# Kernel optimization log

Hardware: AMD Instinct MI355X
Metric: run time of the kernel (lower is better)

The kernel has to match this reference:

```python
import jax, jax.numpy as jnp
from jax import lax

D_MODEL = 1024
BATCH = 16
SEQ = 2048
DEPTH = 1

GRID_W = 64
CTX_LEN = 256
EPS = 1e-6
N_MOD = 9
D_FF = 2816
HEAD_DIM = 64
N_Q_HEADS = 8
N_KV_HEADS = 2
GROUP = N_Q_HEADS // N_KV_HEADS
ATT_WIDTH = N_Q_HEADS * HEAD_DIM
KV_WIDTH = N_KV_HEADS * HEAD_DIM
Q_BLOCK = 128
ROPE_THETA = 10000.0
ROPE_PAIRS = HEAD_DIM // 4
ATT_SCALE = HEAD_DIM ** -0.5
HG_HEADS = 4
HG_DK = 128
HG_DV = 128
HG_WIDTH = HG_HEADS * HG_DK
HG_VWIDTH = HG_HEADS * HG_DV
HG_SCALE = HG_DK ** -0.5
CHUNK = 64
IN_SPLITS = (ATT_WIDTH, KV_WIDTH, KV_WIDTH, HG_WIDTH, HG_VWIDTH, HG_WIDTH, HG_WIDTH, HG_VWIDTH, D_MODEL, D_MODEL)
D_IN = sum(IN_SPLITS)


def rms_norm(x, gain):
    xf = x.astype(jnp.float32)
    y = xf * lax.rsqrt(jnp.mean(xf * xf, axis=-1, keepdims=True) + EPS)
    return (y * gain.astype(jnp.float32)).astype(x.dtype)


def modulation(cvec, w_mod_l, b_mod_l):
    m = jax.nn.silu(cvec) @ w_mod_l + b_mod_l
    return jnp.split(m[:, None, :], N_MOD, axis=-1)


def pre(h, g_pre, shift, scale):
    return rms_norm(h, g_pre) * (1.0 + scale) + shift


def post(y, g_post, gate):
    return gate * rms_norm(y, g_post)


def swiglu(u, w_gate, w_up, w_down):
    return (jax.nn.silu(u @ w_gate) * (u @ w_up)) @ w_down


def heads(a, d):
    return a.reshape(*a.shape[:-1], -1, d)


def split_in(p):
    out, start = [], 0
    for size in IN_SPLITS:
        out.append(p[..., start:start + size])
        start += size
    return out


def axial_rope(rows):
    row = jnp.repeat(jnp.arange(rows, dtype=jnp.float32), GRID_W)
    col = jnp.tile(jnp.arange(GRID_W, dtype=jnp.float32), rows)
    inv_freq = ROPE_THETA ** (-jnp.arange(ROPE_PAIRS, dtype=jnp.float32) / ROPE_PAIRS)
    ang_r = row[:, None] * inv_freq
    ang_c = col[:, None] * inv_freq
    ang = jnp.concatenate([ang_r, ang_r, ang_c, ang_c], axis=-1)
    return jnp.cos(ang), jnp.sin(ang)


def apply_rope(x, cos, sin):
    xa = x.reshape(*x.shape[:-1], 2, 2, ROPE_PAIRS)
    rot = jnp.stack([-xa[..., 1, :], xa[..., 0, :]], axis=-2).reshape(x.shape)
    return x * cos[:, None, :].astype(x.dtype) + rot * sin[:, None, :].astype(x.dtype)


def gqa_softmax(q, k, v):
    s = jnp.einsum('bqkgd,bskd->bkgqs', q, k).astype(jnp.float32) * ATT_SCALE
    p = jax.nn.softmax(s, axis=-1).astype(v.dtype)
    return jnp.einsum('bkgqs,bskd->bqkgd', p, v)


def latent_attention(q, k, v, k_ctx, v_ctx):
    bsz, t = q.shape[:2]
    k_all = jnp.concatenate([k, k_ctx], axis=1)
    v_all = jnp.concatenate([v, v_ctx], axis=1)
    nb = t // Q_BLOCK
    qb = jnp.moveaxis(q.reshape(bsz, nb, Q_BLOCK, N_KV_HEADS, GROUP, HEAD_DIM), 1, 0)
    o = lax.map(lambda qi: gqa_softmax(qi, k_all, v_all), qb)
    return jnp.moveaxis(o, 0, 1).reshape(bsz, t, ATT_WIDTH)


def att_kv(p, k_gain, cos=None, sin=None):
    k = rms_norm(heads(p[1], HEAD_DIM), k_gain)
    if cos is not None:
        k = apply_rope(k, cos, sin)
    return k, heads(p[2], HEAD_DIM)


def att_q(p, q_gain, cos=None, sin=None):
    q = rms_norm(heads(p[0], HEAD_DIM), q_gain)
    if cos is not None:
        q = apply_rope(q, cos, sin)
    return q.reshape(*q.shape[:2], N_KV_HEADS, GROUP, HEAD_DIM)


def forget_gate(f_raw, lb):
    lbh = lb.reshape(HG_HEADS, HG_DK)
    f = lbh + (1.0 - lbh) * jax.nn.sigmoid(heads(f_raw, HG_DK).astype(jnp.float32))
    return 1.0 - f, jnp.log(f)


def chunk_states(k, v, g, s0):
    bsz, t, h, dk = k.shape
    n = t // CHUNK
    kc = k.reshape(bsz, n, CHUNK, h, dk)
    vc = v.reshape(bsz, n, CHUNK, h, -1)
    b = jnp.cumsum(g.reshape(bsz, n, CHUNK, h, dk), axis=2)
    b_last = b[:, :, -1]
    ds = jnp.einsum('bnshk,bnshv->bnhkv', kc * jnp.exp(b_last[:, :, None] - b), vc)

    def step(s, inp):
        ds_n, dec_n = inp
        return dec_n[..., None] * s + ds_n, s

    s_fin, s_prev = lax.scan(step, s0, (jnp.moveaxis(ds, 1, 0), jnp.moveaxis(jnp.exp(b_last), 1, 0)))
    return jnp.moveaxis(s_prev, 0, 1), s_fin, b


def chunk_output(q, k, v, b, s_prev):
    bsz, t, h, dk = q.shape
    n = t // CHUNK
    qc = q.reshape(bsz, n, CHUNK, h, dk)
    kc = k.reshape(bsz, n, CHUNK, h, dk)
    vc = v.reshape(bsz, n, CHUNK, h, -1)
    b_mid = b[:, :, CHUNK // 2 - 1:CHUNK // 2]
    s = jnp.einsum('bnchk,bnshk->bnhcs', qc * jnp.exp(b - b_mid), kc * jnp.exp(b_mid - b))
    s = jnp.where(jnp.tril(jnp.ones((CHUNK, CHUNK), dtype=bool)), s, 0.0)
    o = (jnp.einsum('bnhcs,bnshv->bnchv', s, vc)
         + jnp.einsum('bnchk,bnhkv->bnchv', qc * jnp.exp(b), s_prev))
    return o.reshape(bsz, t, h, -1)


def hgrn_direction(q_x, v_x, f_x, q_c, v_c, f_c, lb):
    k_x, g_x = forget_gate(f_x, lb)
    k_c, g_c = forget_gate(f_c, lb)
    s0 = jnp.zeros((v_c.shape[0], HG_HEADS, HG_DK, HG_DV), jnp.float32)
    sp_c, sf_c, b_c = chunk_states(k_c, v_c, g_c, s0)
    sp_x, _, b_x = chunk_states(k_x, v_x, g_x, sf_c)
    o_x = chunk_output(q_x, k_x, v_x, b_x, sp_x)
    o_c = chunk_output(q_c, k_c, v_c, b_c, sp_c) if q_c is not None else None
    return o_x, o_c


def hg_query(p):
    return jax.nn.silu(heads(p[3], HG_DK).astype(jnp.float32)) * HG_SCALE


def hg_out(o, g_raw, hg_gain, dtype):
    o = rms_norm(o, hg_gain) * jax.nn.silu(heads(g_raw, HG_DV).astype(jnp.float32))
    return o.reshape(*o.shape[:2], HG_VWIDTH).astype(dtype)


def rev(a):
    return jnp.flip(a, axis=1)


def hgrn_branch(px, pc, lb_l, hg_gain, with_ctx):
    q_x = hg_query(px)
    v_x = heads(px[4], HG_DV).astype(jnp.float32)
    v_c = heads(pc[4], HG_DV).astype(jnp.float32)
    q_c = hg_query(pc) if with_ctx else None
    of_x, of_c = hgrn_direction(q_x, v_x, px[5], q_c, v_c, pc[5], lb_l[0])
    ob_x, ob_c = hgrn_direction(rev(q_x), rev(v_x), rev(px[6]),
                                rev(q_c) if with_ctx else None, rev(v_c), rev(pc[6]), lb_l[1])
    o_x = hg_out(of_x + rev(ob_x), px[7], hg_gain, px[7].dtype)
    o_c = hg_out(of_c + rev(ob_c), pc[7], hg_gain, pc[7].dtype) if with_ctx else None
    return o_x, o_c


def merge(p, o_att, o_hg, w_att_out_l, w_hg_out_l, w_o_l):
    y = jax.nn.sigmoid(p[8]) * (o_att @ w_att_out_l) + jax.nn.sigmoid(p[9]) * (o_hg @ w_hg_out_l)
    return y @ w_o_l


def token_mixer(ux, uc, cos, sin, w_in_l, q_gain, k_gain, lb_l, hg_gain,
                w_att_out_l, w_hg_out_l, w_o_l, with_ctx):
    px = split_in(ux @ w_in_l)
    pc = split_in(uc @ w_in_l)
    k_x, v_x = att_kv(px, k_gain, cos, sin)
    k_c, v_c = att_kv(pc, k_gain)
    o_att_x = latent_attention(att_q(px, q_gain, cos, sin), k_x, v_x, k_c, v_c)
    o_hg_x, o_hg_c = hgrn_branch(px, pc, lb_l, hg_gain, with_ctx)
    y_x = merge(px, o_att_x, o_hg_x, w_att_out_l, w_hg_out_l, w_o_l)
    y_c = None
    if with_ctx:
        q_c = att_q(pc, q_gain)
        o_att_c = gqa_softmax(q_c, k_c, v_c).reshape(*uc.shape[:2], ATT_WIDTH)
        y_c = merge(pc, o_att_c, o_hg_c, w_att_out_l, w_hg_out_l, w_o_l)
    return y_x, y_c


def setup_inputs(seed: int = 0) -> dict:
    key = jax.random.key(seed)
    ks = jax.random.split(key, 20)
    nrm = lambda k, shape, s: jax.random.normal(k, shape, jnp.float32) * s
    gain = lambda k, shape: 1.0 + 0.02 * jax.random.normal(k, shape, jnp.float32)
    return {
        "x": nrm(ks[0], (BATCH, SEQ, D_MODEL), 1.0),
        "c": nrm(ks[1], (BATCH, D_MODEL), 1.0),
        "ctx": nrm(ks[2], (BATCH, CTX_LEN, D_MODEL), 1.0),
        "c_ctx": nrm(ks[3], (D_MODEL,), 1.0),
        "w_mod": nrm(ks[4], (DEPTH, D_MODEL, N_MOD * D_MODEL), 0.5 * D_MODEL ** -0.5),
        "b_mod": nrm(ks[5], (DEPTH, N_MOD * D_MODEL), 0.02),
        "norm_pre": gain(ks[6], (DEPTH, 3, D_MODEL)),
        "norm_post": gain(ks[7], (DEPTH, 3, D_MODEL)),
        "ffn_w_gate": nrm(ks[8], (DEPTH, 2, D_MODEL, D_FF), D_MODEL ** -0.5),
        "ffn_w_up": nrm(ks[9], (DEPTH, 2, D_MODEL, D_FF), D_MODEL ** -0.5),
        "ffn_w_down": nrm(ks[10], (DEPTH, 2, D_FF, D_MODEL), D_FF ** -0.5),
        "w_in": nrm(ks[11], (DEPTH, D_MODEL, D_IN), D_MODEL ** -0.5),
        "q_norm": gain(ks[12], (DEPTH, HEAD_DIM)),
        "k_norm": gain(ks[13], (DEPTH, HEAD_DIM)),
        "hg_lower_bound": nrm(ks[14], (2, DEPTH + 1, HG_WIDTH), 0.1),
        "hg_norm": gain(ks[15], (DEPTH, HG_DV)),
        "w_att_out": nrm(ks[16], (DEPTH, ATT_WIDTH, D_MODEL), ATT_WIDTH ** -0.5),
        "w_hg_out": nrm(ks[17], (DEPTH, HG_VWIDTH, D_MODEL), HG_VWIDTH ** -0.5),
        "w_o": nrm(ks[18], (DEPTH, D_MODEL, D_MODEL), D_MODEL ** -0.5),
    }


def reference(x, c, ctx, c_ctx, w_mod, b_mod, norm_pre, norm_post, ffn_w_gate, ffn_w_up, ffn_w_down,
              w_in, q_norm, k_norm, hg_lower_bound, hg_norm, w_att_out, w_hg_out, w_o):
    t = x.shape[1]
    rows = t // GRID_W
    cos, sin = axial_rope(rows)
    lb_all = jnp.cumsum(jax.nn.softmax(hg_lower_bound.astype(jnp.float32), axis=1), axis=1)
    h_c = ctx
    for l in range(DEPTH):
        last = l == DEPTH - 1
        mx = modulation(c, w_mod[l], b_mod[l])
        mc = modulation(c_ctx[None, :], w_mod[l], b_mod[l])
        ffn1 = lambda h, m: 0.5 * post(swiglu(pre(h, norm_pre[l, 0], m[0], m[1]), ffn_w_gate[l, 0],
                                              ffn_w_up[l, 0], ffn_w_down[l, 0]), norm_post[l, 0], m[2])
        x = x + ffn1(x, mx)
        h_c = h_c + ffn1(h_c, mc)
        ux = pre(x, norm_pre[l, 1], mx[3], mx[4])
        uc = pre(h_c, norm_pre[l, 1], mc[3], mc[4])
        y_x, y_c = token_mixer(ux, uc, cos, sin, w_in[l], q_norm[l], k_norm[l], lb_all[:, l], hg_norm[l],
                               w_att_out[l], w_hg_out[l], w_o[l], with_ctx=not last)
        x = x + post(y_x, norm_post[l, 1], mx[5])
        ffn2 = lambda h, m: 0.5 * post(swiglu(pre(h, norm_pre[l, 2], m[6], m[7]), ffn_w_gate[l, 1],
                                              ffn_w_up[l, 1], ffn_w_down[l, 1]), norm_post[l, 2], m[8])
        if not last:
            h_c = h_c + post(y_c, norm_post[l, 1], mc[5])
            h_c = h_c + ffn2(h_c, mc)
        x = x + ffn2(x, mx)
    return x
```

## Files before the change

### kernel.hip

```cpp
#include <hip/hip_runtime.h>
#include <hip/hip_cooperative_groups.h>
#include <cstdio>
#include <cstdint>
namespace cg = cooperative_groups;
__device__ __forceinline__ int opaque_tid() { int t; asm volatile("v_mov_b32 %0, %1" : "=v"(t) : "v"((int)threadIdx.x)); return t; }
namespace pg8 {
#define PG8_LAS __attribute__((address_space(3)))
typedef unsigned short bf16_t;
typedef short bf16x8 __attribute__((ext_vector_type(8)));
typedef float f32x4 __attribute__((ext_vector_type(4)));
typedef unsigned u32x4 __attribute__((ext_vector_type(4)));
constexpr int BM = 256, BK = 64, HALF = 128, HTB = HALF * BK * 2  , STAGE_BYTES = 8 * HTB, NXCD = 8, WGM = 8;

__host__ __device__ __forceinline__ int lds_byte(int r, int c) { const int st = (r >> 4) * 2 + (c >> 5), rr = r & 15, cc = c & 31, ob = rr * 64 + cc * 2; return st * 1024 + (ob ^ (((ob >> 9) & 1) << 5)); }
__host__ __device__ __forceinline__ void stage_rc(int b, int& R, int& C) { const int st = b / 1024, sb = b % 1024, swz = sb ^ (((sb >> 9) & 1) << 5); R = (st >> 1) * 16 + swz / 64; C = (st & 1) * 32 + (swz % 64) / 2; }
__host__ __device__ __forceinline__ int perm32(int rho) { const int n = rho >> 4, i = rho & 15; return 8 * (i >> 2) + 4 * n + (i & 3); }

struct Unit { int pm, pn; };
struct Gemm { const bf16_t* A; const bf16_t* Bt; int M, N, K; };

struct StaticOrder {
    int nM, nN, nwg, G, c;
    __host__ __device__ void init(int M, int N, int G_, int c_) { nM = M / BM; nN = N / BM; nwg = nM * nN; G = G_; c = c_; }
    __host__ __device__ bool next(int i, Unit& u) const {
// ... 61 lines not shown
    }
    for (;;) {
        const bool has_next = S.next(ui + 1, nxt);
        const char* nA = has_next ? (const char*)g.A + (size_t)nxt.pm * tstep : cA; const char* nB = has_next ? (const char*)g.Bt + (size_t)nxt.pn * tstep : cB;
        for (int t = 0; t < nt; t += 2) {
            const bool last = (t == nt - 2);
            if constexpr (Epi::HAS_MID) { if (t == (nt >> 1)) E.mid(acc, cur, wr, wc, fr, fq); }
            const char* a1 = cA + (size_t)(t + 1) * kstep;
            const char* a2 = last ? nA : cA + (size_t)(t + 2) * kstep; const char* b2 = last ? nB : cB + (size_t)(t + 2) * kstep;
            const char* a3 = a2 + kstep; const char* b3 = b2 + kstep;
            if (last && has_next) S.a_ready(nxt);
            if constexpr (SP2) {
            PG8_LDB(B0, 0, 0); PG8_LDB(B1, 0, 1); PG8_SCHED; PG8_LDA(At, 0, 0); PG8_STAGE(PG8_SA(1, 1), a1 + hstep, voffA);
            PG8_WAIT_V(8); PG8_WAIT_L(0); PG8_BAR; PG8_MMA(0, 0, At, B0); PG8_MMA(0, 1, At, B1); PG8_BAR; PG8_SCHED;
            PG8_LDA(At, 0, 1); PG8_STAGE(PG8_SB(0, 0), b2, voffB); PG8_STAGE(PG8_SB(0, 1), b2 + hstep, voffB); PG8_STAGE(PG8_SA(0, 0), a2, voffA);
            PG8_WAIT_V(8); PG8_WAIT_L(0); PG8_BAR; PG8_MMA(1, 0, At, B0); PG8_MMA(1, 1, At, B1); PG8_BAR; PG8_SCHED;
            PG8_LDB(B0, 1, 0); PG8_LDB(B1, 1, 1); PG8_SCHED; PG8_LDA(At, 1, 0); PG8_STAGE(PG8_SA(0, 1), a2 + hstep, voffA);
            PG8_WAIT_V(8); PG8_WAIT_L(0); PG8_BAR; PG8_MMA(0, 0, At, B0); PG8_MMA(0, 1, At, B1); PG8_BAR; PG8_SCHED;
            PG8_LDA(At, 1, 1); PG8_STAGE(PG8_SB(1, 0), b3, voffB); PG8_STAGE(PG8_SB(1, 1), b3 + hstep, voffB); PG8_STAGE(PG8_SA(1, 0), a3, voffA);
            PG8_WAIT_V(8); PG8_WAIT_L(0); PG8_BAR; PG8_MMA(1, 0, At, B0); PG8_MMA(1, 1, At, B1); PG8_BAR; PG8_SCHED;
            } else {
            PG8_LDB(B0, 0, 0); PG8_SCHED; PG8_LDA(At, 0, 0); PG8_STAGE(PG8_SA(1, 1), a1 + hstep, voffA);
            PG8_WAIT_L(8); PG8_BAR; PG8_WAIT_L(0); PG8_MMA(0, 0, At, B0); PG8_BAR; PG8_SCHED;
            PG8_LDB(B1, 0, 1); PG8_STAGE(PG8_SB(0, 0), b2, voffB);
            PG8_BAR; PG8_WAIT_L(0); PG8_MMA(0, 1, At, B1); PG8_BAR;
            PG8_LDA(At, 0, 1); PG8_STAGE(PG8_SA(0, 0), a2, voffA);
            PG8_BAR; PG8_WAIT_L(0); PG8_MMA(1, 0, At, B0); PG8_BAR; PG8_SCHED;
            PG8_STAGE(PG8_SB(0, 1), b2 + hstep, voffB);
            PG8_WAIT_V(6); PG8_BAR; PG8_MMA(1, 1, At, B1); PG8_BAR;
            PG8_LDB(B0, 1, 0); PG8_SCHED; PG8_LDA(At, 1, 0); PG8_STAGE(PG8_SA(0, 1), a2 + hstep, voffA);
            PG8_WAIT_L(8); PG8_BAR; PG8_WAIT_L(0); PG8_MMA(0, 0, At, B0); PG8_BAR; PG8_SCHED;
            PG8_LDB(B1, 1, 1); PG8_STAGE(PG8_SB(1, 0), b3, voffB);
            PG8_BAR; PG8_WAIT_L(0); PG8_MMA(0, 1, At, B1); PG8_BAR;
            PG8_LDA(At, 1, 1); PG8_STAGE(PG8_SA(1, 0), a3, voffA);
            PG8_BAR; PG8_WAIT_L(0); PG8_MMA(1, 0, At, B0); PG8_BAR; PG8_SCHED;
            PG8_STAGE(PG8_SB(1, 1), b3 + hstep, voffB);
            PG8_WAIT_V(6); PG8_BAR; PG8_MMA(1, 1, At, B1); PG8_BAR;
            }
        }
        if constexpr (ALIGN_EPI) { if (wr == 0) PG8_BAR; }
        if constexpr (!Epi::AFTER_DRAIN) { E(acc, cur, wr, wc, fr, fq); S.done(cur); }
        if (!has_next) break;
#pragma unroll
        for (int a = 0; a < 2; ++a)
#pragma unroll
            for (int b = 0; b < 2; ++b)
#pragma unroll
                for (int m = 0; m < 4; ++m)
#pragma unroll
                    for (int n = 0; n < 2; ++n) acc[a][b][m][n] = (f32x4){0.f, 0.f, 0.f, 0.f};
        cur = nxt; cA = nA; cB = nB; ++ui;
        if constexpr (ALIGN_EPI) { if (wr == 1) PG8_BAR; }
    }
    PG8_WAIT_V(0);
    if constexpr (!ALIGN_EPI) { if (wr == 0) PG8_BAR; }
    PG8_BAR;
    if constexpr (Epi::AFTER_DRAIN) { E.fused(acc, cur, wr, wc, fr, fq, lds, wid, lane); S.done(cur); }
#undef PG8_SA
#undef PG8_SB
#undef PG8_STAGE
#undef PG8_LDA
#undef PG8_LDB
#undef PG8_MMA
#undef PG8_WAIT_V
#undef PG8_WAIT_L
#undef PG8_BAR
#undef PG8_SCHED
}
}

#define LAS __attribute__((address_space(3)))
typedef unsigned short bf16_t;
typedef short bf16x8 __attribute__((ext_vector_type(8)));
typedef float f32x4 __attribute__((ext_vector_type(4)));
typedef float f32x16 __attribute__((ext_vector_type(16)));
typedef unsigned u32x4 __attribute__((ext_vector_type(4)));
typedef unsigned u32x2 __attribute__((ext_vector_type(2)));
using pg8::Unit;

constexpr int D = 1024, NB = 16, SEQ = 2048, CTXL = 256, TL = NB * SEQ, TC = NB * CTXL, TT = TL + TC, DFF = 2816, DIN = 5376, NMOD = 9;
constexpr int PW = 4608, PCW = 1536, NKEY = SEQ + CTXL;
constexpr float EPS = 1e-6f;
constexpr int NTHREADS = 512;
constexpr int LDS_BYTES = 131072 + 1024;
constexpr int MISC_OFF = 131072;

constexpr size_t MiB = 1048576;
constexpr size_t WS_MOD = 0;
constexpr size_t WS_LB = 768 * 1024;
constexpr size_t WS_ROPE = 800 * 1024;
constexpr size_t WS_CTL = 900 * 1024;
constexpr size_t WS_WIN = 1 * MiB;
constexpr size_t WS_WAO = WS_WIN + 11010048;
constexpr size_t WS_WHO = WS_WAO + 1 * MiB;
constexpr size_t WS_WO = WS_WHO + 1 * MiB;
constexpr size_t WS_FW = WS_WO + 2 * MiB;
constexpr size_t WS_U = 32 * MiB;
constexpr size_t WS_BIG = 104 * MiB;
constexpr size_t WS_Y = WS_BIG + 198 * MiB;
constexpr size_t WS_Q = 392 * MiB;
constexpr size_t WS_K = 424 * MiB;
constexpr size_t WS_VT = 433 * MiB;
constexpr size_t WS_OHF = 442 * MiB;
constexpr size_t WS_OHB = 474 * MiB;
constexpr size_t WS_END = 506 * MiB;
static_assert(WS_FW + 11534336 + 5767168 <= WS_U, "ws map");
static_assert(WS_WIN + 11010048 == WS_WAO, "ws map");

typedef float f32x2_t __attribute__((ext_vector_type(2)));
typedef __bf16 bf16x2_t __attribute__((ext_vector_type(2)));
__device__ __forceinline__ unsigned pk2(float lo, float hi) { const f32x2_t v = {lo, hi}; const bf16x2_t b = __builtin_convertvector(v, bf16x2_t); return __builtin_bit_cast(unsigned, b); }
__device__ __forceinline__ float bflo(unsigned u) { return __uint_as_float(u << 16); }
__device__ __forceinline__ float bfhi(unsigned u) { return __uint_as_float(u & 0xffff0000u); }
__device__ __forceinline__ float sigmoidf_(float x) { return __builtin_amdgcn_rcpf(1.0f + __builtin_amdgcn_exp2f(-1.4426950408889634f * x)); }
__device__ __forceinline__ float siluf_(float x) { return x * sigmoidf_(x); }
__device__ __forceinline__ unsigned pkh2(float lo, float hi) {
    const unsigned a = (unsigned)__builtin_bit_cast(unsigned short, (_Float16)lo), b = (unsigned)__builtin_bit_cast(unsigned short, (_Float16)hi);
    return a | (b << 16);
}
__device__ __forceinline__ float hlo(unsigned u) { return (float)__builtin_bit_cast(_Float16, (unsigned short)(u & 0xffffu)); }
__device__ __forceinline__ float hhi(unsigned u) { return (float)__builtin_bit_cast(_Float16, (unsigned short)(u >> 16)); }
__device__ __forceinline__ float wave_sum(float v) {
#pragma unroll
    for (int o = 32; o >= 1; o >>= 1) v += __shfl_xor(v, o);
    return v;
}


struct Params {
    const float* in[19];
    float* out;
    unsigned char* ws;
};

__device__ __forceinline__ int map_row(int mode, int n) {
    if (mode == 1) { if (n < 768) { const int tile = n >> 8, w = n & 255, wcq = w >> 6, rem = w & 63, bj = rem >> 5, i = rem & 31; return (tile << 8) + (bj << 7) + (wcq << 5) + i; } return n; }
    if (mode == 2) return ((n >> 7) << 8) + (n & 127);
    if (mode == 3) return ((n >> 7) << 8) + 128 + (n & 127);
    return n;
}
__device__ __forceinline__ void transpose_tile(const float* __restrict__ src, int K, int N, bf16_t* __restrict__ dst, int ld, int mode, int tk, int tn, LAS float* scr) {
    const int tid = opaque_tid();
#pragma unroll
    for (int p = 0; p < 8; ++p) { const int kr = p * 8 + (tid >> 6), nc = tid & 63; scr[nc * 65 + kr] = src[(size_t)(tk * 64 + kr) * N + tn * 64 + nc]; }
    __syncthreads();
    { const int n = tid >> 3, ch = tid & 7; const int nm = map_row(mode, tn * 64 + n);
      float v[8];
#pragma unroll
      for (int j = 0; j < 8; ++j) v[j] = scr[n * 65 + ch * 8 + j];
      u32x4 w; w.x = pk2(v[0], v[1]); w.y = pk2(v[2], v[3]); w.z = pk2(v[4], v[5]); w.w = pk2(v[6], v[7]);
      *(u32x4*)(dst + (size_t)nm * ld + tk * 64 + ch * 8) = w; }
    __syncthreads();
}
struct TJob { const float* src; int K, N; bf16_t* dst; int mode; int ld, koff; };
__device__ __forceinline__ TJob get_job(const Params& p, int set, int j) {
    unsigned char* ws = p.ws;
    if (set == 0) {
        switch (j) {
            case 0: return TJob{p.in[11], D, DIN, (bf16_t*)(ws + WS_WIN), 1, D, 0};
            case 1: return TJob{p.in[8], D, DFF, (bf16_t*)(ws + WS_FW), 2, D, 0};
            case 2: return TJob{p.in[9], D, DFF, (bf16_t*)(ws + WS_FW), 3, D, 0};
            case 3: return TJob{p.in[10], DFF, D, (bf16_t*)(ws + WS_FW + 11534336), 0, DFF, 0};
            case 4: return TJob{p.in[16], 512, D, (bf16_t*)(ws + WS_WAO), 0, 1024, 0};
            case 5: return TJob{p.in[17], 512, D, (bf16_t*)(ws + WS_WAO), 0, 1024, 512};
            default: return TJob{p.in[18], D, D, (bf16_t*)(ws + WS_WO), 0, D, 0};
        }
    }
    switch (j) {
// ... 416 lines not shown
__device__ __forceinline__ void attn_phase(unsigned* ctl, const bf16_t* __restrict__ Kn, const bf16_t* __restrict__ Vt, const bf16_t* __restrict__ QO, bf16_t* __restrict__ OM, LAS unsigned char* lds) {
    volatile LAS unsigned* bc = (volatile LAS unsigned*)(lds + MISC_OFF);
    const int tid = opaque_tid(), wave = tid >> 6, lane = tid & 63, r32 = lane & 31, hh = lane >> 5;
    const int srow = tid >> 3, sch = tid & 7;
    const int kwoff = srow * AK_PITCH + sch * 16, vwoff = AK_BYTES + srow * AV_PITCH + sch * 16;
    const int kroff = r32 * AK_PITCH + 16 * hh, vroff = AK_BYTES + r32 * AV_PITCH + 8 * hh;
    constexpr int NT = NKEY / 64;
    __syncthreads();
    if (tid == 0) bc[0] = atomicAdd(ctl, 1u);
    __syncthreads();
    unsigned cur = bc[0];
    if (cur >= 1024u) return;
    bf16x8 qf[4];
    {
        const int g = cur & 3, qb = (cur >> 2) & 7, bk = cur >> 5, b = bk >> 1, kvh = bk & 1, h = kvh * 4 + g;
        const size_t tok = (size_t)b * SEQ + qb * 256 + wave * 32 + r32;
#pragma unroll
        for (int s = 0; s < 4; ++s) qf[s] = *(const bf16x8*)(QO + tok * 512 + h * 64 + 16 * s + 8 * hh);
        const bf16_t* Kb = Kn + (size_t)bk * NKEY * 64; const bf16_t* Vb = Vt + (size_t)bk * 64 * NKEY;
#pragma unroll
        for (int sb = 0; sb < 2; ++sb) {
            const u32x4 kr = *(const u32x4*)(Kb + (size_t)(sb * 64 + srow) * 64 + sch * 8);
            const u32x4 vr = *(const u32x4*)(Vb + (size_t)srow * NKEY + sb * 64 + sch * 8);
            *(LAS u32x4*)(lds + sb * ATILE_BYTES + kwoff) = kr;
            LAS u32x2* vp = (LAS u32x2*)(lds + sb * ATILE_BYTES + vwoff); vp[0] = (u32x2){vr.x, vr.y}; vp[1] = (u32x2){vr.z, vr.w};
        }
    }
    __syncthreads();
    int bufc = 0, bufn = ATILE_BYTES, bufw = 2 * ATILE_BYTES;
    int par = 1;
    for (;;) {
        const int g = cur & 3, qb = (cur >> 2) & 7, bk = cur >> 5, b = bk >> 1, kvh = bk & 1, h = kvh * 4 + g;
        const size_t tok = (size_t)b * SEQ + qb * 256 + wave * 32 + r32;
        const bf16_t* Kb = Kn + (size_t)bk * NKEY * 64; const bf16_t* Vb = Vt + (size_t)bk * 64 * NKEY;
        const bf16_t* Kbn = Kb; const bf16_t* Vbn = Vb;
        unsigned nxt = 0xffffffffu;
        bf16x8 qn[4];
#pragma unroll
        for (int s = 0; s < 4; ++s) qn[s] = qf[s];
        f32x16 o[2];
#pragma unroll
        for (int i = 0; i < 16; ++i) { o[0][i] = 0.f; o[1][i] = 0.f; }
        float mrun = -1e30f, lrun = 0.f;
        f32x16 sc[2];
#pragma unroll
        for (int kb = 0; kb < 2; ++kb) {
#pragma unroll
            for (int i = 0; i < 16; ++i) sc[kb][i] = 0.f;
#pragma unroll
            for (int ks = 0; ks < 4; ++ks) { const bf16x8 a = *(const LAS bf16x8*)(lds + bufc + kroff + 32 * kb * AK_PITCH + 32 * ks);
                sc[kb] = __builtin_amdgcn_mfma_f32_32x32x16_bf16(a, qf[ks], sc[kb], 0, 0, 0); }
        }
        f32x16 sd[2];
        for (int t = 0; t < NT; t += 2) {
            if (t == NT - 8) { if (tid == 0) bc[par] = atomicAdd(ctl, 1u); }
            if (t == NT - 4) {
                nxt = bc[par];
                if (nxt < 1024u) {
                    const int gn = nxt & 3, qbn = (nxt >> 2) & 7, bkn = nxt >> 5, bn = bkn >> 1, hn = (bkn & 1) * 4 + gn;
                    Kbn = Kn + (size_t)bkn * NKEY * 64; Vbn = Vt + (size_t)bkn * 64 * NKEY;
                    const size_t tokn = (size_t)bn * SEQ + qbn * 256 + wave * 32 + r32;
#pragma unroll
                    for (int s = 0; s < 4; ++s) qn[s] = *(const bf16x8*)(QO + tokn * 512 + hn * 64 + 16 * s + 8 * hh);
                }
            }
            ATT_TILE(t, sc, sd);
            ATT_TILE(t + 1, sd, sc);
        }
        const float l = lrun + __shfl_xor(lrun, 32); const float inv = 1.0f / l;
#pragma unroll
        for (int db = 0; db < 2; ++db)
#pragma unroll
            for (int g4 = 0; g4 < 4; ++g4) {
                u32x2 w; w.x = pk2(o[db][4 * g4] * inv, o[db][4 * g4 + 1] * inv); w.y = pk2(o[db][4 * g4 + 2] * inv, o[db][4 * g4 + 3] * inv);
                *(u32x2*)(OM + tok * 1024 + h * 64 + 32 * db + 8 * g4 + 4 * hh) = w;
            }
        if (nxt >= 1024u) break;
        cur = nxt; par ^= 1;
#pragma unroll
        for (int s = 0; s < 4; ++s) qf[s] = qn[s];
    }
}

constexpr int HQ1 = 0, HK1 = 17408, HQH = 34816, HKT = 52224, HVT = 68608, HAI = 84992, HTOT = 94208, HEL = 102400;
constexpr int HP = 272;
__device__ __forceinline__ int swz128(int row, int s) { return row * 128 + (((((s >> 3) ^ (row >> 3) ^ (row >> 1)) & 7)) << 4) + (s & 7) * 2; }
__device__ __forceinline__ void hgrn_item(int item, const bf16_t* __restrict__ P, const bf16_t* __restrict__ Pc, bf16_t* __restrict__ OHF, bf16_t* __restrict__ OHB, LAS unsigned char* lds) {
    const int dir = item & 1, head = (item >> 1) & 3, b = item >> 3;
    const int tid = opaque_tid(), w = tid >> 6, lane = tid & 63, l15 = lane & 15, q4 = lane >> 4;
    const int cgi = tid & 31, sg = tid >> 5;
    const int sp = tid >> 4, vg = tid & 15;
    bf16_t* Oout = dir ? OHB : OHF;
    f32x4 S[8];
#pragma unroll
    for (int i = 0; i < 8; ++i) S[i] = (f32x4){0.f, 0.f, 0.f, 0.f};
#define HG_LOAD(NC) do { const int n_ = (NC); const bool ic_ = n_ < 4; const int nn_ = ic_ ? n_ : n_ - 4; \
        _Pragma("unroll") for (int st = 0; st < 4; ++st) { const int pos = 64 * nn_ + 4 * sg + st; \
            if (ic_) { const int tk = dir ? (CTXL - 1 - pos) : pos; const bf16_t* rp = Pc + (size_t)(b * CTXL + tk) * PCW; \
                kraw[st] = *(const u32x2*)(rp + 512 + dir * 512 + head * 128 + 4 * cgi); qraw[st] = (u32x2){0u, 0u}; } \
            else { const int tk = dir ? (SEQ - 1 - pos) : pos; const bf16_t* rp = P + (size_t)(b * SEQ + tk) * PW; \
                kraw[st] = *(const u32x2*)(rp + 1024 + dir * 512 + head * 128 + 4 * cgi); qraw[st] = *(const u32x2*)(rp + head * 128 + 4 * cgi); } } \
        _Pragma("unroll") for (int e = 0; e < 2; ++e) { const int pos = 64 * nn_ + 2 * sp + e; \
            if (ic_) { const int tk = dir ? (CTXL - 1 - pos) : pos; vraw[e] = *(const u32x4*)(Pc + (size_t)(b * CTXL + tk) * PCW + head * 128 + 8 * vg); } \
            else { const int tk = dir ? (SEQ - 1 - pos) : pos; vraw[e] = *(const u32x4*)(P + (size_t)(b * SEQ + tk) * PW + 512 + head * 128 + 8 * vg); } } } while (0)
    u32x2 kraw[4], qraw[4]; u32x4 vraw[2];
    HG_LOAD(0);
    for (int n = 0; n < 36; ++n) {
        const bool isctx = n < 4; const int nn = isctx ? n : n - 4;
        f32x4 kv[4], El[4];
#pragma unroll
        for (int st = 0; st < 4; ++st) {
            kv[st] = (f32x4){hlo(kraw[st].x), hhi(kraw[st].x), hlo(kraw[st].y), hhi(kraw[st].y)};
            const f32x4 f = 1.0f - kv[st];
            El[st] = (st == 0) ? f : El[st - 1] * f;
        }
        *(LAS f32x4*)(lds + HTOT + (sg * 128 + 4 * cgi) * 4) = El[3];
        __syncthreads();
        f32x4 pre = (f32x4){1.f, 1.f, 1.f, 1.f}, mypre = pre, emid = pre;
#pragma unroll
        for (int s2 = 0; s2 < 16; ++s2) {
            const f32x4 tv = *(const LAS f32x4*)(lds + HTOT + (s2 * 128 + 4 * cgi) * 4);
            if (s2 == sg) mypre = pre;
            pre *= tv;
            if (s2 == 7) emid = pre;
        }
        const f32x4 elast = pre;
        f32x4 remid; remid[0] = __frcp_rn(emid[0]); remid[1] = __frcp_rn(emid[1]); remid[2] = __frcp_rn(emid[2]); remid[3] = __frcp_rn(emid[3]);
        f32x4 kh[4], Rv[4];
        { const f32x4 E3 = mypre * El[3];
          Rv[3][0] = __builtin_amdgcn_rcpf(E3[0]); Rv[3][1] = __builtin_amdgcn_rcpf(E3[1]); Rv[3][2] = __builtin_amdgcn_rcpf(E3[2]); Rv[3][3] = __builtin_amdgcn_rcpf(E3[3]);
          Rv[2] = Rv[3] * (1.0f - kv[3]); Rv[1] = Rv[2] * (1.0f - kv[2]); Rv[0] = Rv[1] * (1.0f - kv[1]); }
#pragma unroll
        for (int st = 0; st < 4; ++st) {
            const f32x4 E = mypre * El[st];
            const f32x4 R = Rv[st];
            const f32x4 kr = kv[st] * R;
            kh[st] = kr * elast;
            if (!isctx) {
                const f32x4 qv = (f32x4){bflo(qraw[st].x), bfhi(qraw[st].x), bflo(qraw[st].y), bfhi(qraw[st].y)};
                const f32x4 qe = qv * E, q1 = qe * remid, k1 = kr * emid;
                const int off = (4 * sg + st) * HP + 8 * cgi;
                *(LAS u32x2*)(lds + HQH + off) = (u32x2){pk2(qe[0], qe[1]), pk2(qe[2], qe[3])};
                *(LAS u32x2*)(lds + HQ1 + off) = (u32x2){pk2(q1[0], q1[1]), pk2(q1[2], q1[3])};
                *(LAS u32x2*)(lds + HK1 + off) = (u32x2){pk2(k1[0], k1[1]), pk2(k1[2], k1[3])};
            }
        }
#pragma unroll
        for (int i = 0; i < 4; ++i) {
            const int ch = 4 * cgi + i;
            *(LAS u32x2*)(lds + HKT + swz128(ch, 4 * sg)) = (u32x2){pk2(kh[0][i], kh[1][i]), pk2(kh[2][i], kh[3][i])};
        }
        if (sg == 0) *(LAS f32x4*)(lds + HEL + 16 * cgi) = elast;
        {
            const unsigned a[4] = {vraw[0].x, vraw[0].y, vraw[0].z, vraw[0].w}, c2[4] = {vraw[1].x, vraw[1].y, vraw[1].z, vraw[1].w};
#pragma unroll
            for (int i = 0; i < 4; ++i) {
                const unsigned lo = (a[i] & 0xffffu) | (c2[i] << 16), hi = (a[i] >> 16) | (c2[i] & 0xffff0000u);
                *(LAS unsigned*)(lds + HVT + swz128(8 * vg + 2 * i, 2 * sp)) = lo;
                *(LAS unsigned*)(lds + HVT + swz128(8 * vg + 2 * i + 1, 2 * sp)) = hi;
            }
        }
        if (n + 1 < 36) HG_LOAD(n + 1);
        __syncthreads();
        f32x4 O[4];
#pragma unroll
        for (int i = 0; i < 4; ++i) O[i] = (f32x4){0.f, 0.f, 0.f, 0.f};
        if (!isctx) {
#pragma unroll
            for (int tt = 0; tt < 2; ++tt) {
                const int tl = 2 * w + tt, st_ = tl >> 2, ct = tl & 3;
                f32x4 c4 = (f32x4){0.f, 0.f, 0.f, 0.f};
                if (st_ <= ct) {
#pragma unroll
                    for (int ks = 0; ks < 4; ++ks) {
                        const bf16x8 a = *(const LAS bf16x8*)(lds + HK1 + (16 * st_ + l15) * HP + (32 * ks + 8 * q4) * 2);
                        const bf16x8 bb = *(const LAS bf16x8*)(lds + HQ1 + (16 * ct + l15) * HP + (32 * ks + 8 * q4) * 2);
                        c4 = __builtin_amdgcn_mfma_f32_16x16x32_bf16(a, bb, c4, 0, 0, 0);
                    }
                    const int cc = 16 * ct + l15, s0 = 16 * st_ + 4 * q4;
#pragma unroll
                    for (int j = 0; j < 4; ++j) if (s0 + j > cc) c4[j] = 0.f;
                }
                *(LAS u32x2*)(lds + HAI + (16 * ct + l15) * 144 + (16 * st_ + 4 * q4) * 2) = (u32x2){pk2(c4[0], c4[1]), pk2(c4[2], c4[3])};
            }
#pragma unroll
            for (int ks = 0; ks < 4; ++ks) {
                const f32x4 s0 = S[2 * ks], s1 = S[2 * ks + 1];
                const bf16x8 a = __builtin_bit_cast(bf16x8, (u32x4){pk2(s0[0], s0[1]), pk2(s0[2], s0[3]), pk2(s1[0], s1[1]), pk2(s1[2], s1[3])});
#pragma unroll
                for (int ct = 0; ct < 4; ++ct) {
                    LAS unsigned char* qp = lds + HQH + (16 * ct + l15) * HP + (32 * ks + 4 * q4) * 2;
                    const u32x2 lo = *(const LAS u32x2*)qp, hi = *(const LAS u32x2*)(qp + 32);
                    const bf16x8 bb = __builtin_bit_cast(bf16x8, (u32x4){lo.x, lo.y, hi.x, hi.y});
                    O[ct] = __builtin_amdgcn_mfma_f32_16x16x32_bf16(a, bb, O[ct], 0, 0, 0);
                }
            }
            __syncthreads();
#pragma unroll
            for (int ks = 0; ks < 2; ++ks) {
                const bf16x8 a = *(const LAS bf16x8*)(lds + HVT + swz128(16 * w + l15, 32 * ks + 8 * q4));
#pragma unroll
                for (int ct = 0; ct < 4; ++ct) {
                    const bf16x8 bb = *(const LAS bf16x8*)(lds + HAI + (16 * ct + l15) * 144 + (32 * ks + 8 * q4) * 2);
                    O[ct] = __builtin_amdgcn_mfma_f32_16x16x32_bf16(a, bb, O[ct], 0, 0, 0);
                }
            }
#pragma unroll
            for (int ct = 0; ct < 4; ++ct) {
                const int pos = 64 * nn + 16 * ct + l15; const int tk = dir ? (SEQ - 1 - pos) : pos;
                *(u32x2*)(Oout + (size_t)(b * SEQ + tk) * 512 + head * 128 + 16 * w + 4 * q4) = (u32x2){pk2(O[ct][0], O[ct][1]), pk2(O[ct][2], O[ct][3])};
            }
        }
        {
            bf16x8 vb2[2];
#pragma unroll
            for (int ks = 0; ks < 2; ++ks) vb2[ks] = *(const LAS bf16x8*)(lds + HVT + swz128(16 * w + l15, 32 * ks + 8 * q4));
#pragma unroll
            for (int cht = 0; cht < 8; ++cht) {
                const f32x4 el = *(const LAS f32x4*)(lds + HEL + (16 * cht + 4 * q4) * 4);
                S[cht] *= el;
#pragma unroll
                for (int ks = 0; ks < 2; ++ks) {
                    const bf16x8 a = *(const LAS bf16x8*)(lds + HKT + swz128(16 * cht + l15, 32 * ks + 8 * q4));
                    S[cht] = __builtin_amdgcn_mfma_f32_16x16x32_bf16(a, vb2[ks], S[cht], 0, 0, 0);
                }
            }
        }
    }
    __syncthreads();
}

__device__ __forceinline__ void hg_out_pass(const bf16_t* __restrict__ OHF, const bf16_t* __restrict__ OHB, const bf16_t* __restrict__ P, const float* __restrict__ hgain, bf16_t* __restrict__ OM) {
    const int tid_ = opaque_tid(); const int lane = tid_ & 63, wave = tid_ >> 6;
    float gn[8];
#pragma unroll
    for (int e = 0; e < 8; ++e) gn[e] = hgain[(lane & 15) * 8 + e];
    const int W = (int)gridDim.x * 8, gw = (int)blockIdx.x * 8 + wave;
    const int rpw = (TL + W - 1) / W;
    const int r0 = gw * rpw, r1 = (r0 + rpw < TL) ? r0 + rpw : TL;
    if (r0 < r1) {
        u32x4 a = *(const u32x4*)(OHF + (size_t)r0 * 512 + lane * 8), c = *(const u32x4*)(OHB + (size_t)r0 * 512 + lane * 8), gt = *(const u32x4*)(P + (size_t)r0 * PW + 2048 + lane * 8);
        for (int r = r0; r < r1; ++r) {
            u32x4 an = a, cn = c, gtn = gt;
            if (r + 1 < r1) { an = *(const u32x4*)(OHF + (size_t)(r + 1) * 512 + lane * 8); cn = *(const u32x4*)(OHB + (size_t)(r + 1) * 512 + lane * 8); gtn = *(const u32x4*)(P + (size_t)(r + 1) * PW + 2048 + lane * 8); }
            float v[8] = {bflo(a.x) + bflo(c.x), bfhi(a.x) + bfhi(c.x), bflo(a.y) + bflo(c.y), bfhi(a.y) + bfhi(c.y), bflo(a.z) + bflo(c.z), bfhi(a.z) + bfhi(c.z), bflo(a.w) + bflo(c.w), bfhi(a.w) + bfhi(c.w)};
            float ss = 0.f;
#pragma unroll
            for (int e = 0; e < 8; ++e) ss += v[e] * v[e];
            ss += __shfl_xor(ss, 1); ss += __shfl_xor(ss, 2); ss += __shfl_xor(ss, 4); ss += __shfl_xor(ss, 8);
            const float rstd = rsqrtf(ss * (1.0f / 128.0f) + EPS);
            const float gg[8] = {bflo(gt.x), bfhi(gt.x), bflo(gt.y), bfhi(gt.y), bflo(gt.z), bfhi(gt.z), bflo(gt.w), bfhi(gt.w)};
#pragma unroll
            for (int e = 0; e < 8; ++e) v[e] = v[e] * rstd * gn[e] * gg[e];
            u32x4 wv; wv.x = pk2(v[0], v[1]); wv.y = pk2(v[2], v[3]); wv.z = pk2(v[4], v[5]); wv.w = pk2(v[6], v[7]);
            *(u32x4*)(OM + (size_t)r * 1024 + 512 + lane * 8) = wv;
            a = an; c = cn; gt = gtn;
        }
    }
}

#define XB_TMO      128
#define XB_XCNT(j)  (256  + 64 * (j))
#define XB_XCNT(j)  (256  + 64 * (j))
#define XB_XSUB(j)  (1280 + 64 * (j))
#define XB_XGEN(j)  (2304 + 64 * (j))
#define XB_TOP      3328
#define XB_TOPGEN   3392
#define XCD_BAR_WORDS 3456
#define XB_SPIN_CAP (1u << 18)

__device__ __forceinline__ unsigned xb_ld(unsigned* p)              { return __hip_atomic_load(p, __ATOMIC_RELAXED, __HIP_MEMORY_SCOPE_AGENT); }
__device__ __forceinline__ unsigned xb_add(unsigned* p, unsigned v) { return __hip_atomic_fetch_add(p, v, __ATOMIC_RELAXED, __HIP_MEMORY_SCOPE_AGENT); }
__device__ __forceinline__ unsigned xb_xcc_id() { return (unsigned)__builtin_amdgcn_s_getreg((3 << 11) | 20) & 0xFu; }
#define XB_SPIN(cond, bar) do { unsigned _sp = 0; while (cond) { __builtin_amdgcn_s_sleep(1); \
    if ((++_sp & 255u) == 0u) { if (xb_ld(&(bar)[XB_TMO])) break; if (_sp > XB_SPIN_CAP) { atomicAdd(&(bar)[XB_TMO], 1u); break; } } } } while (0)

struct XcdBarrier {
    unsigned* bar; unsigned x;
    volatile LAS unsigned* st;
};

__device__ __forceinline__ XcdBarrier xcd_barrier_post(unsigned* bar, volatile LAS unsigned* st) {
    XcdBarrier b; b.bar = bar; b.x = xb_xcc_id(); b.st = st;
    if (threadIdx.x == 0) (void)xb_add(&bar[XB_XCNT(b.x)], 1u);
    return b;
}
__device__ __forceinline__ void xcd_barrier_complete(unsigned* bar, unsigned x, unsigned& nloc, unsigned& nx) {
    const unsigned G = gridDim.x * gridDim.y * gridDim.z;
    unsigned sum, cnt, mine, sp = 0u;
    for (;;) {
        sum = 0u; cnt = 0u; mine = 0u;
#pragma unroll
        for (unsigned j = 0; j < 16; ++j) { const unsigned c = xb_ld(&bar[XB_XCNT(j)]); sum += c; cnt += (c > 0u) ? 1u : 0u; mine = (j == x) ? c : mine; }
        if (sum == G) break;
        __builtin_amdgcn_s_sleep(1);
        if ((++sp & 255u) == 0u) { if (xb_ld(&bar[XB_TMO])) break; if (sp > XB_SPIN_CAP) { atomicAdd(&bar[XB_TMO], 1u); break; } }
    }
    nloc = mine > 0u ? mine : 1u; nx = cnt > 0u ? cnt : 1u;
}

__device__ __forceinline__ void xcd_barrier(const XcdBarrier& b) {
    asm volatile("s_waitcnt vmcnt(0)" ::: "memory");
    __syncthreads();
    if (threadIdx.x == 0) {
        unsigned* bar = b.bar;
        __builtin_amdgcn_s_waitcnt(0);
        unsigned nloc = b.st[0], nx = b.st[1];
        if (nloc == 0u) { xcd_barrier_complete(bar, b.x, nloc, nx); b.st[0] = nloc; b.st[1] = nx; }
        const unsigned old = xb_add(&bar[XB_XSUB(b.x)], 1u);
        const unsigned gen = old / nloc;
        if (old + 1u == (gen + 1u) * nloc) {
            __builtin_amdgcn_fence(__ATOMIC_RELEASE, "agent");
// ... 110 lines not shown
```

Baseline: 2.246 ms.

## Double-buffer HGRN chunk preparation to overlap next-chunk prep with current MFMA work

The HGRN2 chunkwise scan now keeps two LDS images of the per-chunk operands (scaled q, k, k-transposed, v-transposed, decay vectors). It prepares chunk n+1 and issues global loads for chunk n+2 while chunk n's intra-chunk and state-update MFMAs run, and it removes the unused q1/k1 staging buffers and the emid/remid reciprocals. This aims to hide the prep arithmetic and load latency behind the matrix work and drop redundant stores. In exchange, LDS use grows to about 154 KB per block, which can lower occupancy or affect other phases that share the same allocation.

```diff
diff --git a/kernel.hip b/kernel.hip
--- a/kernel.hip
+++ b/kernel.hip
@@ -167,8 +167,8 @@
 constexpr int PW = 4608, PCW = 1536, NKEY = SEQ + CTXL;
 constexpr float EPS = 1e-6f;
 constexpr int NTHREADS = 512;
-constexpr int LDS_BYTES = 131072 + 1024;
-constexpr int MISC_OFF = 131072;
+constexpr int LDS_BYTES = 153600 + 1024;
+constexpr int MISC_OFF = 153600;
 
 constexpr size_t MiB = 1048576;
 constexpr size_t WS_MOD = 0;
@@ -751,18 +751,11 @@
     }
 }
 
-constexpr int HQ1 = 0, HK1 = 17408, HQH = 34816, HKT = 52224, HVT = 68608, HAI = 84992, HTOT = 94208, HEL = 102400;
+constexpr int HG_IMG = 67584, HG_QH = 0, HG_KB = 17408, HG_KT = 34816, HG_VT = 51200;
+constexpr int HG_AI = 2 * HG_IMG, HG_TOT = HG_AI + 9216, HG_EL = HG_TOT + 8192;
+constexpr int HG_END = HG_EL + 1024;
 constexpr int HP = 272;
 __device__ __forceinline__ int swz128(int row, int s) { return row * 128 + (((((s >> 3) ^ (row >> 3) ^ (row >> 1)) & 7)) << 4) + (s & 7) * 2; }
-__device__ __forceinline__ void hgrn_item(int item, const bf16_t* __restrict__ P, const bf16_t* __restrict__ Pc, bf16_t* __restrict__ OHF, bf16_t* __restrict__ OHB, LAS unsigned char* lds) {
-    const int dir = item & 1, head = (item >> 1) & 3, b = item >> 3;
-    const int tid = opaque_tid(), w = tid >> 6, lane = tid & 63, l15 = lane & 15, q4 = lane >> 4;
-    const int cgi = tid & 31, sg = tid >> 5;
-    const int sp = tid >> 4, vg = tid & 15;
-    bf16_t* Oout = dir ? OHB : OHF;
-    f32x4 S[8];
-#pragma unroll
-    for (int i = 0; i < 8; ++i) S[i] = (f32x4){0.f, 0.f, 0.f, 0.f};
 #define HG_LOAD(NC) do { const int n_ = (NC); const bool ic_ = n_ < 4; const int nn_ = ic_ ? n_ : n_ - 4; \
         _Pragma("unroll") for (int st = 0; st < 4; ++st) { const int pos = 64 * nn_ + 4 * sg + st; \
             if (ic_) { const int tk = dir ? (CTXL - 1 - pos) : pos; const bf16_t* rp = Pc + (size_t)(b * CTXL + tk) * PCW; \
@@ -772,65 +765,64 @@
         _Pragma("unroll") for (int e = 0; e < 2; ++e) { const int pos = 64 * nn_ + 2 * sp + e; \
             if (ic_) { const int tk = dir ? (CTXL - 1 - pos) : pos; vraw[e] = *(const u32x4*)(Pc + (size_t)(b * CTXL + tk) * PCW + head * 128 + 8 * vg); } \
             else { const int tk = dir ? (SEQ - 1 - pos) : pos; vraw[e] = *(const u32x4*)(P + (size_t)(b * SEQ + tk) * PW + 512 + head * 128 + 8 * vg); } } } while (0)
+#define HG_PREP_A() do { \
+        _Pragma("unroll") for (int st = 0; st < 4; ++st) { \
+            kv[st] = (f32x4){hlo(kraw[st].x), hhi(kraw[st].x), hlo(kraw[st].y), hhi(kraw[st].y)}; \
+            const f32x4 f_ = 1.0f - kv[st]; \
+            El[st] = (st == 0) ? f_ : El[st - 1] * f_; } \
+        *(LAS f32x4*)(lds + HG_TOT + (sg * 128 + 4 * cgi) * 4) = El[3]; } while (0)
+#define HG_PREP_B(PCTX, IB, ES) do { \
+        f32x4 pre = (f32x4){1.f, 1.f, 1.f, 1.f}, mypre = pre; \
+        _Pragma("unroll") for (int s2 = 0; s2 < 16; ++s2) { \
+            const f32x4 tv = *(const LAS f32x4*)(lds + HG_TOT + (s2 * 128 + 4 * cgi) * 4); \
+            if (s2 == sg) mypre = pre; \
+            pre *= tv; } \
+        const f32x4 elast = pre; \
+        f32x4 kh[4], Rv[4]; \
+        { const f32x4 E3 = mypre * El[3]; \
+          Rv[3][0] = __builtin_amdgcn_rcpf(E3[0]); Rv[3][1] = __builtin_amdgcn_rcpf(E3[1]); Rv[3][2] = __builtin_amdgcn_rcpf(E3[2]); Rv[3][3] = __builtin_amdgcn_rcpf(E3[3]); \
+          Rv[2] = Rv[3] * (1.0f - kv[3]); Rv[1] = Rv[2] * (1.0f - kv[2]); Rv[0] = Rv[1] * (1.0f - kv[1]); } \
+        _Pragma("unroll") for (int st = 0; st < 4; ++st) { \
+            const f32x4 E = mypre * El[st]; \
+            const f32x4 kr = kv[st] * Rv[st]; \
+            kh[st] = kr * elast; \
+            if (!(PCTX)) { \
+                const f32x4 qv = (f32x4){bflo(qraw[st].x), bfhi(qraw[st].x), bflo(qraw[st].y), bfhi(qraw[st].y)}; \
+                const f32x4 qe = qv * E; \
+                const int off = (4 * sg + st) * HP + 8 * cgi; \
+                *(LAS u32x2*)(lds + (IB) + HG_QH + off) = (u32x2){pk2(qe[0], qe[1]), pk2(qe[2], qe[3])}; \
+                *(LAS u32x2*)(lds + (IB) + HG_KB + off) = (u32x2){pk2(kr[0], kr[1]), pk2(kr[2], kr[3])}; } } \
+        _Pragma("unroll") for (int i = 0; i < 4; ++i) { \
+            const int ch = 4 * cgi + i; \
+            *(LAS u32x2*)(lds + (IB) + HG_KT + swz128(ch, 4 * sg)) = (u32x2){pk2(kh[0][i], kh[1][i]), pk2(kh[2][i], kh[3][i])}; } \
+        if (sg == 0) *(LAS f32x4*)(lds + HG_EL + (ES) * 512 + 16 * cgi) = elast; \
+        { const unsigned a_[4] = {vraw[0].x, vraw[0].y, vraw[0].z, vraw[0].w}, c2_[4] = {vraw[1].x, vraw[1].y, vraw[1].z, vraw[1].w}; \
+          _Pragma("unroll") for (int i = 0; i < 4; ++i) { \
+              const unsigned lo = (a_[i] & 0xffffu) | (c2_[i] << 16), hi = (a_[i] >> 16) | (c2_[i] & 0xffff0000u); \
+              *(LAS unsigned*)(lds + (IB) + HG_VT + swz128(8 * vg + 2 * i, 2 * sp)) = lo; \
+              *(LAS unsigned*)(lds + (IB) + HG_VT + swz128(8 * vg + 2 * i + 1, 2 * sp)) = hi; } } } while (0)
+__device__ __forceinline__ void hgrn_item(int item, const bf16_t* __restrict__ P, const bf16_t* __restrict__ Pc, bf16_t* __restrict__ OHF, bf16_t* __restrict__ OHB, LAS unsigned char* lds) {
+    const int dir = item & 1, head = (item >> 1) & 3, b = item >> 3;
+    const int tid = opaque_tid(), w = tid >> 6, lane = tid & 63, l15 = lane & 15, q4 = lane >> 4;
+    const int cgi = tid & 31, sg = tid >> 5;
+    const int sp = tid >> 4, vg = tid & 15;
+    bf16_t* Oout = dir ? OHB : OHF;
+    f32x4 S[8];
+#pragma unroll
+    for (int i = 0; i < 8; ++i) S[i] = (f32x4){0.f, 0.f, 0.f, 0.f};
     u32x2 kraw[4], qraw[4]; u32x4 vraw[2];
+    f32x4 kv[4], El[4];
     HG_LOAD(0);
+    HG_PREP_A();
+    __syncthreads();
+    HG_PREP_B(true, 0, 0);
+    HG_LOAD(1);
+    __syncthreads();
     for (int n = 0; n < 36; ++n) {
         const bool isctx = n < 4; const int nn = isctx ? n : n - 4;
-        f32x4 kv[4], El[4];
-#pragma unroll
-        for (int st = 0; st < 4; ++st) {
-            kv[st] = (f32x4){hlo(kraw[st].x), hhi(kraw[st].x), hlo(kraw[st].y), hhi(kraw[st].y)};
-            const f32x4 f = 1.0f - kv[st];
-            El[st] = (st == 0) ? f : El[st - 1] * f;
-        }
-        *(LAS f32x4*)(lds + HTOT + (sg * 128 + 4 * cgi) * 4) = El[3];
-        __syncthreads();
-        f32x4 pre = (f32x4){1.f, 1.f, 1.f, 1.f}, mypre = pre, emid = pre;
-#pragma unroll
-        for (int s2 = 0; s2 < 16; ++s2) {
-            const f32x4 tv = *(const LAS f32x4*)(lds + HTOT + (s2 * 128 + 4 * cgi) * 4);
-            if (s2 == sg) mypre = pre;
-            pre *= tv;
-            if (s2 == 7) emid = pre;
-        }
-        const f32x4 elast = pre;
-        f32x4 remid; remid[0] = __frcp_rn(emid[0]); remid[1] = __frcp_rn(emid[1]); remid[2] = __frcp_rn(emid[2]); remid[3] = __frcp_rn(emid[3]);
-        f32x4 kh[4], Rv[4];
-        { const f32x4 E3 = mypre * El[3];
-          Rv[3][0] = __builtin_amdgcn_rcpf(E3[0]); Rv[3][1] = __builtin_amdgcn_rcpf(E3[1]); Rv[3][2] = __builtin_amdgcn_rcpf(E3[2]); Rv[3][3] = __builtin_amdgcn_rcpf(E3[3]);
-          Rv[2] = Rv[3] * (1.0f - kv[3]); Rv[1] = Rv[2] * (1.0f - kv[2]); Rv[0] = Rv[1] * (1.0f - kv[1]); }
-#pragma unroll
-        for (int st = 0; st < 4; ++st) {
-            const f32x4 E = mypre * El[st];
-            const f32x4 R = Rv[st];
-            const f32x4 kr = kv[st] * R;
-            kh[st] = kr * elast;
-            if (!isctx) {
-                const f32x4 qv = (f32x4){bflo(qraw[st].x), bfhi(qraw[st].x), bflo(qraw[st].y), bfhi(qraw[st].y)};
-                const f32x4 qe = qv * E, q1 = qe * remid, k1 = kr * emid;
-                const int off = (4 * sg + st) * HP + 8 * cgi;
-                *(LAS u32x2*)(lds + HQH + off) = (u32x2){pk2(qe[0], qe[1]), pk2(qe[2], qe[3])};
-                *(LAS u32x2*)(lds + HQ1 + off) = (u32x2){pk2(q1[0], q1[1]), pk2(q1[2], q1[3])};
-                *(LAS u32x2*)(lds + HK1 + off) = (u32x2){pk2(k1[0], k1[1]), pk2(k1[2], k1[3])};
-            }
-        }
-#pragma unroll
-        for (int i = 0; i < 4; ++i) {
-            const int ch = 4 * cgi + i;
-            *(LAS u32x2*)(lds + HKT + swz128(ch, 4 * sg)) = (u32x2){pk2(kh[0][i], kh[1][i]), pk2(kh[2][i], kh[3][i])};
-        }
-        if (sg == 0) *(LAS f32x4*)(lds + HEL + 16 * cgi) = elast;
-        {
-            const unsigned a[4] = {vraw[0].x, vraw[0].y, vraw[0].z, vraw[0].w}, c2[4] = {vraw[1].x, vraw[1].y, vraw[1].z, vraw[1].w};
-#pragma unroll
-            for (int i = 0; i < 4; ++i) {
-                const unsigned lo = (a[i] & 0xffffu) | (c2[i] << 16), hi = (a[i] >> 16) | (c2[i] & 0xffff0000u);
-                *(LAS unsigned*)(lds + HVT + swz128(8 * vg + 2 * i, 2 * sp)) = lo;
-                *(LAS unsigned*)(lds + HVT + swz128(8 * vg + 2 * i + 1, 2 * sp)) = hi;
-            }
-        }
-        if (n + 1 < 36) HG_LOAD(n + 1);
-        __syncthreads();
+        const int cbuf = (n & 1) * HG_IMG, nbuf = HG_IMG - cbuf;
+        const bool has_next = n + 1 < 36;
+        if (has_next) HG_PREP_A();
         f32x4 O[4];
 #pragma unroll
         for (int i = 0; i < 4; ++i) O[i] = (f32x4){0.f, 0.f, 0.f, 0.f};
@@ -842,15 +834,15 @@
                 if (st_ <= ct) {
 #pragma unroll
                     for (int ks = 0; ks < 4; ++ks) {
-                        const bf16x8 a = *(const LAS bf16x8*)(lds + HK1 + (16 * st_ + l15) * HP + (32 * ks + 8 * q4) * 2);
-                        const bf16x8 bb = *(const LAS bf16x8*)(lds + HQ1 + (16 * ct + l15) * HP + (32 * ks + 8 * q4) * 2);
+                        const bf16x8 a = *(const LAS bf16x8*)(lds + cbuf + HG_KB + (16 * st_ + l15) * HP + (32 * ks + 8 * q4) * 2);
+                        const bf16x8 bb = *(const LAS bf16x8*)(lds + cbuf + HG_QH + (16 * ct + l15) * HP + (32 * ks + 8 * q4) * 2);
                         c4 = __builtin_amdgcn_mfma_f32_16x16x32_bf16(a, bb, c4, 0, 0, 0);
                     }
                     const int cc = 16 * ct + l15, s0 = 16 * st_ + 4 * q4;
 #pragma unroll
                     for (int j = 0; j < 4; ++j) if (s0 + j > cc) c4[j] = 0.f;
                 }
-                *(LAS u32x2*)(lds + HAI + (16 * ct + l15) * 144 + (16 * st_ + 4 * q4) * 2) = (u32x2){pk2(c4[0], c4[1]), pk2(c4[2], c4[3])};
+                *(LAS u32x2*)(lds + HG_AI + (16 * ct + l15) * 144 + (16 * st_ + 4 * q4) * 2) = (u32x2){pk2(c4[0], c4[1]), pk2(c4[2], c4[3])};
             }
 #pragma unroll
             for (int ks = 0; ks < 4; ++ks) {
@@ -858,19 +850,23 @@
                 const bf16x8 a = __builtin_bit_cast(bf16x8, (u32x4){pk2(s0[0], s0[1]), pk2(s0[2], s0[3]), pk2(s1[0], s1[1]), pk2(s1[2], s1[3])});
 #pragma unroll
                 for (int ct = 0; ct < 4; ++ct) {
-                    LAS unsigned char* qp = lds + HQH + (16 * ct + l15) * HP + (32 * ks + 4 * q4) * 2;
+                    LAS unsigned char* qp = lds + cbuf + HG_QH + (16 * ct + l15) * HP + (32 * ks + 4 * q4) * 2;
                     const u32x2 lo = *(const LAS u32x2*)qp, hi = *(const LAS u32x2*)(qp + 32);
                     const bf16x8 bb = __builtin_bit_cast(bf16x8, (u32x4){lo.x, lo.y, hi.x, hi.y});
                     O[ct] = __builtin_amdgcn_mfma_f32_16x16x32_bf16(a, bb, O[ct], 0, 0, 0);
                 }
             }
-            __syncthreads();
+        }
+        __syncthreads();
+        if (has_next) { if (n + 1 < 4) HG_PREP_B(true, nbuf, (n + 1) & 1); else HG_PREP_B(false, nbuf, (n + 1) & 1);
+            if (n + 2 < 36) HG_LOAD(n + 2); }
+        if (!isctx) {
 #pragma unroll
             for (int ks = 0; ks < 2; ++ks) {
-                const bf16x8 a = *(const LAS bf16x8*)(lds + HVT + swz128(16 * w + l15, 32 * ks + 8 * q4));
+                const bf16x8 a = *(const LAS bf16x8*)(lds + cbuf + HG_VT + swz128(16 * w + l15, 32 * ks + 8 * q4));
 #pragma unroll
                 for (int ct = 0; ct < 4; ++ct) {
-                    const bf16x8 bb = *(const LAS bf16x8*)(lds + HAI + (16 * ct + l15) * 144 + (32 * ks + 8 * q4) * 2);
+                    const bf16x8 bb = *(const LAS bf16x8*)(lds + HG_AI + (16 * ct + l15) * 144 + (32 * ks + 8 * q4) * 2);
                     O[ct] = __builtin_amdgcn_mfma_f32_16x16x32_bf16(a, bb, O[ct], 0, 0, 0);
                 }
             }
@@ -883,20 +879,20 @@
         {
             bf16x8 vb2[2];
 #pragma unroll
-            for (int ks = 0; ks < 2; ++ks) vb2[ks] = *(const LAS bf16x8*)(lds + HVT + swz128(16 * w + l15, 32 * ks + 8 * q4));
+            for (int ks = 0; ks < 2; ++ks) vb2[ks] = *(const LAS bf16x8*)(lds + cbuf + HG_VT + swz128(16 * w + l15, 32 * ks + 8 * q4));
 #pragma unroll
             for (int cht = 0; cht < 8; ++cht) {
-                const f32x4 el = *(const LAS f32x4*)(lds + HEL + (16 * cht + 4 * q4) * 4);
+                const f32x4 el = *(const LAS f32x4*)(lds + HG_EL + (n & 1) * 512 + (16 * cht + 4 * q4) * 4);
                 S[cht] *= el;
 #pragma unroll
                 for (int ks = 0; ks < 2; ++ks) {
-                    const bf16x8 a = *(const LAS bf16x8*)(lds + HKT + swz128(16 * cht + l15, 32 * ks + 8 * q4));
+                    const bf16x8 a = *(const LAS bf16x8*)(lds + cbuf + HG_KT + swz128(16 * cht + l15, 32 * ks + 8 * q4));
                     S[cht] = __builtin_amdgcn_mfma_f32_16x16x32_bf16(a, vb2[ks], S[cht], 0, 0, 0);
                 }
             }
         }
-    }
-    __syncthreads();
+        __syncthreads();
+    }
 }
 
 __device__ __forceinline__ void hg_out_pass(const bf16_t* __restrict__ OHF, const bf16_t* __restrict__ OHB, const bf16_t* __restrict__ P, const float* __restrict__ hgain, bf16_t* __restrict__ OM) {
```

Result: no change. 2.240 ms (-0.3%).
